# Performance work log

Hardware: AMD Instinct MI355X
Metric: run time of the kernel (lower is better)

Reference implementation:

```python
"""Hybrid bidirectional encoder block: parallel multi-head latent attention (DeepSeek-V3 style MLA,
low-rank compressed KV + decoupled rotary key) and bidirectional mLSTM matrix memory (xLSTM,
chunkwise-parallel, stabilised), merged by per-channel sigmoid gates (Griffin-style), followed by a
squared-ReLU MLP sub-layer and a final RMSNorm.

Inputs : x (BATCH, SEQ, D_MODEL) float32, positions (BATCH, SEQ) int32, per-layer parameters
         stacked on a leading DEPTH axis.
Output : (BATCH, SEQ, D_MODEL)
"""
import jax, jax.numpy as jnp
from jax import lax

D_MODEL = 1024
BATCH = 2
SEQ = 8192
DEPTH = 1

MLA_HEADS = 8
MLA_Q_LORA = 384
MLA_KV_LORA = 256
MLA_NOPE = 64
MLA_ROPE = 32
MLA_V = 64
MLA_W = MLA_HEADS * MLA_V
ROPE_THETA = 10000.0
Q_BLOCK = 128
MLSTM_HEADS = 4
MLSTM_DH = 128
MLSTM_W = MLSTM_HEADS * MLSTM_DH
MLSTM_CHUNK = 64
CONV_WIDTH = 5
D_FF = 4 * D_MODEL
NORM_EPS = 1e-6
IN_SPLITS = (MLA_Q_LORA, MLA_KV_LORA, MLA_ROPE, MLSTM_W, MLSTM_W, MLSTM_W, MLSTM_W, 4 * MLSTM_HEADS, D_MODEL, D_MODEL)
IN_COLS = MLA_Q_LORA + MLA_KV_LORA + MLA_ROPE + 4 * MLSTM_W + 4 * MLSTM_HEADS + 2 * D_MODEL


def rmsnorm(x, g):
    xf = x.astype(jnp.float32)
    y = xf * lax.rsqrt(jnp.mean(xf * xf, axis=-1, keepdims=True) + NORM_EPS)
    return (y * g.astype(jnp.float32)).astype(x.dtype)


def split_cols(h):
    outs, off = [], 0
    for w in IN_SPLITS:
        outs.append(h[..., off:off + w])
        off += w
    return outs


def rope_tables(positions):
    inv_freq = ROPE_THETA ** (-jnp.arange(0, MLA_ROPE, 2, dtype=jnp.float32) / MLA_ROPE)
    ang = positions.astype(jnp.float32)[..., None] * inv_freq
    return jnp.cos(ang), jnp.sin(ang)


def apply_rope(x, cos, sin):
    xf = x.astype(jnp.float32)
    half = xf.shape[-1] // 2
    x1, x2 = xf[..., :half], xf[..., half:]
    return jnp.concatenate([x1 * cos - x2 * sin, x2 * cos + x1 * sin], axis=-1).astype(x.dtype)


def mla_attention(q_nope, q_rope, k_nope, k_rope, v):
    B, S, H, _ = q_nope.shape
    nb = S // Q_BLOCK
    scale = (MLA_NOPE + MLA_ROPE) ** -0.5
    qn = q_nope.reshape(B, nb, Q_BLOCK, H, MLA_NOPE).swapaxes(0, 1)
    qr = q_rope.reshape(B, nb, Q_BLOCK, H, MLA_ROPE).swapaxes(0, 1)
    kn = k_nope.astype(jnp.float32)
    kr = k_rope.astype(jnp.float32)
    vf = v.astype(jnp.float32)

    def block(args):
        qn_b, qr_b = args
        s = (jnp.einsum('bqhd,bkhd->bhqk', qn_b.astype(jnp.float32), kn)
             + jnp.einsum('bqhd,bkd->bhqk', qr_b.astype(jnp.float32), kr))
        p = jax.nn.softmax(s * scale, axis=-1)
        return jnp.einsum('bhqk,bkhd->bqhd', p, vf)

    o = lax.map(block, (qn, qr))
    return o.swapaxes(0, 1).reshape(B, S, H * MLA_V).astype(v.dtype)


def mla_branch(c_q, c_kv, k_rope_raw, cos, sin, q_norm_g, w_uq, kv_norm_g, w_ukv):
    B, S, _ = c_q.shape
    q = (rmsnorm(c_q, q_norm_g) @ w_uq).reshape(B, S, MLA_HEADS, MLA_NOPE + MLA_ROPE)
    q_nope = q[..., :MLA_NOPE]
    q_rope = apply_rope(q[..., MLA_NOPE:], cos[:, :, None, :], sin[:, :, None, :])
    k_rope = apply_rope(k_rope_raw, cos, sin)
    kv = (rmsnorm(c_kv, kv_norm_g) @ w_ukv).reshape(B, S, MLA_HEADS, MLA_NOPE + MLA_V)
    k_nope, v = kv[..., :MLA_NOPE], kv[..., MLA_NOPE:]
    return mla_attention(q_nope, q_rope, k_nope, k_rope, v)


def mlstm_chunkwise(q, k, v, i_pre, f_pre):
    """Stabilised mLSTM, chunkwise-parallel, one direction (forward in time).
    q,k (B,H,S,dk) v (B,H,S,dv) i_pre,f_pre (B,H,S). Returns h (B,H,S,dv) float32."""
    B, H, S, DK = q.shape
    DV = v.shape[-1]
    L = MLSTM_CHUNK
    NC = S // L
    qc = q.astype(jnp.float32).reshape(B, H, NC, L, DK)
    kc = k.astype(jnp.float32).reshape(B, H, NC, L, DK) * (DK ** -0.5)
    vc = v.astype(jnp.float32).reshape(B, H, NC, L, DV)
    log_f = jax.nn.log_sigmoid(f_pre.astype(jnp.float32)).reshape(B, H, NC, L)
    log_i = i_pre.astype(jnp.float32).reshape(B, H, NC, L)
    b = jnp.cumsum(log_f, axis=-1)
    b_last = b[..., -1]
    w_end = b_last[..., None] - b + log_i

    def step(carry, inp):
        C, n, m = carry
        k_c, v_c, w_c, bl = inp
        m_new = jnp.maximum(bl + m, jnp.max(w_c, axis=-1))
        decay = jnp.exp(bl + m - m_new)
        w = jnp.exp(w_c - m_new[..., None])
        C_new = decay[..., None, None] * C + jnp.einsum('bhl,bhlk,bhlv->bhkv', w, k_c, v_c)
        n_new = decay[..., None] * n + jnp.einsum('bhl,bhlk->bhk', w, k_c)
        return (C_new, n_new, m_new), (C, n, m)

    init = (jnp.zeros((B, H, DK, DV), jnp.float32), jnp.zeros((B, H, DK), jnp.float32),
            jnp.zeros((B, H), jnp.float32))
    xs = (jnp.moveaxis(kc, 2, 0), jnp.moveaxis(vc, 2, 0), jnp.moveaxis(w_end, 2, 0), jnp.moveaxis(b_last, 2, 0))
    _, (C_prev, n_prev, m_prev) = lax.scan(step, init, xs)
    C_prev = jnp.moveaxis(C_prev, 0, 2)
    n_prev = jnp.moveaxis(n_prev, 0, 2)
    m_prev = jnp.moveaxis(m_prev, 0, 2)

    mask = jnp.tril(jnp.ones((L, L), dtype=bool))
    D = jnp.where(mask, b[..., :, None] - b[..., None, :] + log_i[..., None, :], -jnp.inf)
    inter_log = b + m_prev[..., None]
    m_t = jnp.maximum(inter_log, jnp.max(D, axis=-1))
    inter_w = jnp.exp(inter_log - m_t)
    qk = jnp.einsum('bhctd,bhcsd->bhcts', qc, kc) * jnp.exp(D - m_t[..., None])
    num = inter_w[..., None] * jnp.einsum('bhctk,bhckv->bhctv', qc, C_prev) + jnp.einsum('bhcts,bhcsv->bhctv', qk, vc)
    den = inter_w * jnp.einsum('bhctk,bhck->bhct', qc, n_prev) + jnp.sum(qk, axis=-1)
    h = num / jnp.maximum(jnp.abs(den), jnp.exp(-m_t))[..., None]
    return h.reshape(B, H, S, DV)


def mlstm_branch(mq, mk, mv, mo, mgates, conv_w, conv_b, ig_b, fg_b, out_norm_g):
    B, S, _ = mq.shape
    qk = jnp.concatenate([mq, mk], axis=-1)
    qk = lax.conv_general_dilated(qk, conv_w, window_strides=(1,),
                                  padding=[(CONV_WIDTH // 2, CONV_WIDTH // 2)],
                                  dimension_numbers=('NWC', 'WIO', 'NWC'),
                                  feature_group_count=2 * MLSTM_W) + conv_b
    qk = jax.nn.silu(qk)

    def heads(t):
        return t.reshape(B, S, MLSTM_HEADS, MLSTM_DH).transpose(0, 2, 1, 3)

    q, k, v = heads(qk[..., :MLSTM_W]), heads(qk[..., MLSTM_W:]), heads(mv)
    g = mgates.reshape(B, S, 2, 2, MLSTM_HEADS)
    i_pre = (g[:, :, :, 0, :] + ig_b).transpose(2, 0, 3, 1)
    f_pre = (g[:, :, :, 1, :] + fg_b).transpose(2, 0, 3, 1)
    h_fwd = mlstm_chunkwise(q, k, v, i_pre[0], f_pre[0])
    h_bwd = jnp.flip(mlstm_chunkwise(jnp.flip(q, 2), jnp.flip(k, 2), jnp.flip(v, 2),
                                     jnp.flip(i_pre[1], -1), jnp.flip(f_pre[1], -1)), 2)
    h = h_fwd + h_bwd
    h = h * lax.rsqrt(jnp.mean(h * h, axis=-1, keepdims=True) + NORM_EPS)
    h = h.transpose(0, 2, 1, 3).reshape(B, S, MLSTM_W) * out_norm_g.astype(jnp.float32)
    return (h * jax.nn.sigmoid(mo.astype(jnp.float32))).astype(mq.dtype)


def setup_inputs(seed: int = 0) -> dict:
    key = jax.random.key(seed)
    ks = jax.random.split(key, 24)

    def nrm(k, shape, fan_in):
        return jax.random.normal(k, shape, jnp.float32) * (fan_in ** -0.5)

    def gain(k, shape):
        return 1.0 + 0.02 * jax.random.normal(k, shape, jnp.float32)

    x = jax.random.normal(ks[0], (BATCH, SEQ, D_MODEL), jnp.float32)
    offset = jax.random.randint(ks[1], (BATCH, 1), 0, 1024, dtype=jnp.int32)
    positions = jnp.arange(SEQ, dtype=jnp.int32)[None, :] + offset
    fgate_base = jnp.linspace(3.0, 6.0, MLSTM_HEADS, dtype=jnp.float32)
    return {
        "x": x,
        "positions": positions,
        "norm_mix_g": gain(ks[2], (DEPTH, D_MODEL)),
        "w_in": nrm(ks[3], (DEPTH, D_MODEL, IN_COLS), D_MODEL),
        "mla_q_norm_g": gain(ks[4], (DEPTH, MLA_Q_LORA)),
        "mla_w_uq": nrm(ks[5], (DEPTH, MLA_Q_LORA, MLA_HEADS * (MLA_NOPE + MLA_ROPE)), MLA_Q_LORA),
        "mla_kv_norm_g": gain(ks[6], (DEPTH, MLA_KV_LORA)),
        "mla_w_ukv": nrm(ks[7], (DEPTH, MLA_KV_LORA, MLA_HEADS * (MLA_NOPE + MLA_V)), MLA_KV_LORA),
        "mlstm_conv_w": nrm(ks[8], (DEPTH, CONV_WIDTH, 1, 2 * MLSTM_W), CONV_WIDTH),
        "mlstm_conv_b": 0.02 * jax.random.normal(ks[9], (DEPTH, 2 * MLSTM_W), jnp.float32),
        "mlstm_igate_b": 0.1 * jax.random.normal(ks[10], (DEPTH, 2, MLSTM_HEADS), jnp.float32),
        "mlstm_fgate_b": fgate_base + 0.1 * jax.random.normal(ks[11], (DEPTH, 2, MLSTM_HEADS), jnp.float32),
        "mlstm_out_norm_g": gain(ks[12], (DEPTH, MLSTM_W)),
        "w_branch_mla": nrm(ks[13], (DEPTH, MLA_W, D_MODEL), MLA_W),
        "w_branch_mlstm": nrm(ks[14], (DEPTH, MLSTM_W, D_MODEL), MLSTM_W),
        "w_out": nrm(ks[15], (DEPTH, D_MODEL, D_MODEL), D_MODEL),
        "norm_mlp_g": gain(ks[16], (DEPTH, D_MODEL)),
        "w_mlp_up": nrm(ks[17], (DEPTH, D_MODEL, D_FF), D_MODEL),
        "w_mlp_down": nrm(ks[18], (DEPTH, D_FF, D_MODEL), D_FF),
        "norm_final_g": gain(ks[19], (D_MODEL,)),
    }


def reference(x, positions, norm_mix_g, w_in, mla_q_norm_g, mla_w_uq, mla_kv_norm_g, mla_w_ukv,
              mlstm_conv_w, mlstm_conv_b, mlstm_igate_b, mlstm_fgate_b, mlstm_out_norm_g,
              w_branch_mla, w_branch_mlstm, w_out, norm_mlp_g, w_mlp_up, w_mlp_down, norm_final_g):
    cos, sin = rope_tables(positions)
    for l in range(DEPTH):
        h = rmsnorm(x, norm_mix_g[l])
        c_q, c_kv, k_rope, mq, mk, mv, mo, mgates, gate_a, gate_b = split_cols(h @ w_in[l])
        y_attn = mla_branch(c_q, c_kv, k_rope, cos, sin, mla_q_norm_g[l], mla_w_uq[l],
                            mla_kv_norm_g[l], mla_w_ukv[l])
        y_mlstm = mlstm_branch(mq, mk, mv, mo, mgates, mlstm_conv_w[l], mlstm_conv_b[l],
                               mlstm_igate_b[l], mlstm_fgate_b[l], mlstm_out_norm_g[l])
        merged = (jax.nn.sigmoid(gate_a) * (y_attn @ w_branch_mla[l])
                  + jax.nn.sigmoid(gate_b) * (y_mlstm @ w_branch_mlstm[l]))
        x = x + merged @ w_out[l]
        u = rmsnorm(x, norm_mlp_g[l]) @ w_mlp_up[l]
        x = x + jnp.square(jax.nn.relu(u)) @ w_mlp_down[l]
    return rmsnorm(x, norm_final_g)
```

## Files before the change

### kernel.hip

```cpp
#include <hip/hip_runtime.h>
#include <hip/hip_bf16.h>
#include <cstdio>
#include <cstdint>

#ifndef PROBE_DUP
#define PROBE_DUP 0
#endif
#ifndef MK_SPLIT
#define MK_SPLIT 0
#endif

#define LAS __attribute__((address_space(3)))
#define GAS __attribute__((address_space(1)))
typedef unsigned short bf16_t;
typedef short bf16x8 __attribute__((ext_vector_type(8)));
typedef short s16x4 __attribute__((ext_vector_type(4)));
typedef float f32x4 __attribute__((ext_vector_type(4)));
typedef float f32x16 __attribute__((ext_vector_type(16)));
typedef unsigned u32x4 __attribute__((ext_vector_type(4)));
typedef unsigned u32x2 __attribute__((ext_vector_type(2)));
typedef float f32x2_t __attribute__((ext_vector_type(2)));
typedef __bf16 bf16x2_t __attribute__((ext_vector_type(2)));

constexpr int BATCH = 2, SEQ = 8192, DMODEL = 1024, M = BATCH * SEQ;
// ... 5 lines not shown

constexpr size_t MiB = 1u << 20;
constexpr size_t WS_CTL = 0, CTL_ZERO_BYTES = 128 * 1024;
constexpr size_t WS_WIN = 1 * MiB;
constexpr size_t WS_WUQ = WS_WIN + (size_t)NIN * 1024 * 2;
constexpr size_t WS_WUKV = WS_WUQ + 768 * 384 * 2;
constexpr size_t WS_WBM = 12 * MiB, WS_WBL = 13 * MiB, WS_WOUT = 14 * MiB, WS_WUP = 16 * MiB, WS_WDN = 24 * MiB;
constexpr size_t WS_ROPE = 32 * MiB;
constexpr size_t WS_SSQ = 34 * MiB;
constexpr size_t WS_SSQ1 = WS_SSQ + 24 * (size_t)M * 4;
constexpr size_t WS_SSQ2 = WS_SSQ1 + 16 * (size_t)M * 4;
constexpr size_t WS_G32 = WS_SSQ2 + 16 * (size_t)M * 4;
constexpr size_t WS_UN = WS_G32 + (size_t)M * 16 * 4;
constexpr size_t WS_BL = WS_UN + 16 * 128 * 128 * 4;
constexpr size_t WS_ML = WS_BL + 16 * 128 * 4;
constexpr size_t WS_MP = WS_ML + 16 * 128 * 4;
static_assert(WS_MP + 16 * 128 * 4 <= 40 * MiB, "misc region");
static_assert(WS_WUKV + 1024 * 256 * 2 <= WS_WBM, "weights");
constexpr size_t WS_H0 = 40 * MiB, WS_HQK = 64 * MiB, WS_HVO = 96 * MiB, WS_HG = 128 * MiB;
constexpr size_t WS_R = 192 * MiB;
constexpr size_t WS_XN = WS_R, WS_UC = WS_R, WS_QC = WS_R + 16 * MiB, WS_KC = WS_R + 32 * MiB, WS_VTG = WS_R + 48 * MiB, WS_G1 = WS_R, WS_MERGED = WS_R + 32 * MiB, WS_X1B = WS_R;
constexpr size_t WS_ACT = 40 * MiB;
constexpr size_t WS_YA = 40 * MiB;
constexpr size_t WS_YM = WS_HVO + 512 * 2;
constexpr size_t WS_END = 256 * MiB;
constexpr size_t DO_Q = 0, DO_KV = 24 * MiB, DO_KR = 56 * MiB;
constexpr int CW_BAR = 4096, CW_CNT = 16384, CW_P5 = 24576, CW_G2 = 24704, CW_G0 = 24768, CW_S3 = 24832, CW_G1 = 25920;
static_assert((CW_BAR + 3456) * 4 <= 128 * 1024 && (CW_CNT + 64 * 64) * 4 <= 128 * 1024, "control words inside the per-call memset");

__device__ __forceinline__ unsigned pk2(float lo, float hi) { f32x2_t v = {lo, hi}; bf16x2_t b = __builtin_convertvector(v, bf16x2_t); return __builtin_bit_cast(unsigned, b); }
__device__ __forceinline__ float bflo(unsigned w) { return __uint_as_float(w << 16); }
__device__ __forceinline__ float bfhi(unsigned w) { return __uint_as_float(w & 0xffff0000u); }
__device__ __forceinline__ float bf2f(bf16_t h) { return __uint_as_float((unsigned)h << 16); }
__device__ __forceinline__ float sigmoidf_(float x) { return __builtin_amdgcn_rcpf(1.f + __expf(-x)); }
__device__ __forceinline__ float dot4(f32x4 a) { return (a[0] * a[0] + a[1] * a[1]) + (a[2] * a[2] + a[3] * a[3]); }
#define LDS_WAIT() asm volatile("s_waitcnt lgkmcnt(0)" ::: "memory")
#define VM_WAIT() asm volatile("s_waitcnt vmcnt(0)" ::: "memory")

namespace pg8 {
#define PG8_LAS __attribute__((address_space(3)))
constexpr int BM = 256, BK = 64, HALF = 128, HTB = HALF * BK * 2, STAGE_BYTES = 8 * HTB, NXCD = 8, WGM = 8;
__host__ __device__ __forceinline__ int lds_byte(int r, int c) { const int st = (r >> 4) * 2 + (c >> 5), rr = r & 15, cc = c & 31, ob = rr * 64 + cc * 2; return st * 1024 + (ob ^ (((ob >> 9) & 1) << 5)); }
__host__ __device__ __forceinline__ void stage_rc(int b, int& R, int& C) { const int st = b / 1024, sb = b % 1024, swz = sb ^ (((sb >> 9) & 1) << 5); R = (st >> 1) * 16 + swz / 64; C = (st & 1) * 32 + (swz % 64) / 2; }
__host__ __device__ __forceinline__ int perm32(int rho) { const int n = rho >> 4, i = rho & 15; return 8 * (i >> 2) + 4 * n + (i & 3); }
struct Unit { int pm, pn; };
struct Gemm { const bf16_t* A; const bf16_t* Bt; int M, N, K, lda, ldb; };
struct StaticOrder {
// ... 37 lines not shown
#pragma unroll
    for (int a = 0; a < 2; ++a)
#pragma unroll
        for (int b = 0; b < 2; ++b)
#pragma unroll
            for (int m = 0; m < 4; ++m)
#pragma unroll
                for (int n = 0; n < 2; ++n) acc[a][b][m][n] = (f32x4){0.f, 0.f, 0.f, 0.f};
    bf16x8 At[4][2], B0[2][2], B1[2][2];
    const char* cA = (const char*)g.A + (size_t)cur.pm * tstepA; const char* cB = (const char*)g.Bt + (size_t)cur.pn * tstepB;
    PG8_STAGE(PG8_SB(0, 0), cB, voffB); PG8_STAGE(PG8_SB(0, 1), cB + hstepB, voffB); PG8_STAGE(PG8_SA(0, 0), cA, voffA); PG8_STAGE(PG8_SA(0, 1), cA + hstepA, voffA);
    if (wr == 1) PG8_BAR;
    PG8_WAIT_V(2); PG8_BAR;
    PG8_STAGE(PG8_SB(1, 0), cB + kstep, voffB); PG8_STAGE(PG8_SA(1, 0), cA + kstep, voffA); PG8_STAGE(PG8_SB(1, 1), cB + hstepB + kstep, voffB);
    PG8_WAIT_V(6); PG8_BAR;
    if constexpr (Epi::HAS_INIT) E.init(acc, cur, wr, wc, fr, fq);
    for (;;) {
        const bool has_next = S.next(ui + 1, nxt);
        const char* nA = has_next ? (const char*)g.A + (size_t)nxt.pm * tstepA : cA; const char* nB = has_next ? (const char*)g.Bt + (size_t)nxt.pn * tstepB : cB;
#pragma unroll 1
        for (int t = 0; t < nt; t += 2) {
            if constexpr (Epi::HAS_MID) { if (t == (nt >> 1)) { E.mid(acc, cur, wr, wc, fr, fq); PG8_SCHED; } }
            const bool last = (t == nt - 2);
            size_t d1 = 0, d2 = 0; if constexpr (Epi::HAS_A2) { d1 = (t + 1 >= (nt >> 1)) ? E.a2delta : 0; d2 = (t + 2 >= (nt >> 1)) ? E.a2delta : 0; }
            const char* a1 = cA + (size_t)(t + 1) * kstep + d1;
            const char* a2 = last ? nA : cA + (size_t)(t + 2) * kstep + d2; const char* b2 = last ? nB : cB + (size_t)(t + 2) * kstep;
            const char* a3 = a2 + kstep; const char* b3 = b2 + kstep;
            PG8_LDB(B0, 0, 0); PG8_LDB(B1, 0, 1); PG8_SCHED; PG8_LDA(At, 0, 0); PG8_STAGE(PG8_SA(1, 1), a1 + hstepA, voffA);
            PG8_WAIT_V(8); PG8_WAIT_L(0); PG8_BAR; PG8_MMA(0, 0, At, B0); PG8_MMA(0, 1, At, B1); PG8_BAR; PG8_SCHED;
            PG8_LDA(At, 0, 1); PG8_STAGE(PG8_SB(0, 0), b2, voffB); PG8_STAGE(PG8_SB(0, 1), b2 + hstepB, voffB); PG8_STAGE(PG8_SA(0, 0), a2, voffA);
            PG8_WAIT_V(8); PG8_WAIT_L(0); PG8_BAR; PG8_MMA(1, 0, At, B0); PG8_MMA(1, 1, At, B1); PG8_BAR; PG8_SCHED;
            PG8_LDB(B0, 1, 0); PG8_LDB(B1, 1, 1); PG8_SCHED; PG8_LDA(At, 1, 0); PG8_STAGE(PG8_SA(0, 1), a2 + hstepA, voffA);
            PG8_WAIT_V(8); PG8_WAIT_L(0); PG8_BAR; PG8_MMA(0, 0, At, B0); PG8_MMA(0, 1, At, B1); PG8_BAR; PG8_SCHED;
            PG8_LDA(At, 1, 1); PG8_STAGE(PG8_SB(1, 0), b3, voffB); PG8_STAGE(PG8_SB(1, 1), b3 + hstepB, voffB); PG8_STAGE(PG8_SA(1, 0), a3, voffA);
            PG8_WAIT_V(8); PG8_WAIT_L(0); PG8_BAR; PG8_MMA(1, 0, At, B0); PG8_MMA(1, 1, At, B1); PG8_BAR; PG8_SCHED;
        }
        if (wr == 0) PG8_BAR;
        if constexpr (Epi::HAS_PREP) { E.prep(cur, lds + STAGE_BYTES + 1024, tid); PG8_WAIT_L(0); PG8_BAR; }
        if constexpr (Epi::FINAL) E.fused(acc, cur, wr, wc, fr, fq, lds + STAGE_BYTES + 1024, tid);
        else E(acc, cur, wr, wc, fr, fq, lds + STAGE_BYTES + 1024);
        if (!has_next) break;
#pragma unroll
        for (int a = 0; a < 2; ++a)
#pragma unroll
            for (int b = 0; b < 2; ++b)
#pragma unroll
                for (int m = 0; m < 4; ++m)
#pragma unroll
                    for (int n = 0; n < 2; ++n) acc[a][b][m][n] = (f32x4){0.f, 0.f, 0.f, 0.f};
// ... 8 lines not shown
#undef PG8_STAGE
#undef PG8_LDA
#undef PG8_LDB
#undef PG8_MMA
#undef PG8_WAIT_V
#undef PG8_WAIT_L
#undef PG8_BAR
#undef PG8_SCHED
}
}

#define EPI_ROWS_BEGIN  _Pragma("unroll") for (int ai = 0; ai < 2; ++ai) _Pragma("unroll") for (int m = 0; m < 4; ++m) { const int row = row0 + ai * 128 + m * 16;
#define EPI_ROWS_END    asm volatile("" ::: "memory"); }
#define EPI_HALF_BEGIN  _Pragma("unroll") for (int ai = 0; ai < 2; ++ai) {
#define EPI_HALF_END    asm volatile("" ::: "memory"); }
#define EPI_M_LOOP      _Pragma("unroll") for (int m = 0; m < 4; ++m) { const int row = row0 + ai * 128 + m * 16;
__device__ __forceinline__ u32x4 pack8(f32x4 v0, f32x4 v1) { u32x4 w; w.x = pk2(v0[0], v0[1]); w.y = pk2(v0[2], v0[3]); w.z = pk2(v1[0], v1[1]); w.w = pk2(v1[2], v1[3]); return w; }
__device__ __forceinline__ void unpack8(u32x4 w, f32x4& v0, f32x4& v1) { v0 = (f32x4){bflo(w.x), bfhi(w.x), bflo(w.y), bfhi(w.y)}; v1 = (f32x4){bflo(w.z), bfhi(w.z), bflo(w.w), bfhi(w.w)}; }
typedef f32x4 acc_t[2][2][4][2];
__device__ __forceinline__ void st8wt(void* p, u32x2 v) { asm volatile("global_store_dwordx2 %0, %1, off sc1" :: "v"(p), "v"(v) : "memory"); }
__device__ __forceinline__ void st16wt(void* p, u32x4 v) { asm volatile("global_store_dwordx4 %0, %1, off sc1\n\ts_nop 2" :: "v"(p), "v"(v) : "memory"); }

struct EpiIn {
    static constexpr bool HAS_PREP = false, FINAL = false, HAS_MID = false, HAS_INIT = false, HAS_A2 = false;
    bf16_t *H0, *HQK, *HVO, *HG; float* SSQ; float* G32;
    __device__ __forceinline__ void operator()(const acc_t& acc, const pg8::Unit& u, int wr, int wc, int fr, int fq, LAS unsigned char* tab) const {
        bf16_t* base; int ld, ct; const int pn = u.pn;
        if (pn < 3) { base = H0; ld = 768; ct = pn * 256; }
        else if (pn < 7) { base = HQK; ld = 1024; ct = (pn - 3) * 256; }
        else if (pn < 11) { base = HVO; ld = 1024; ct = (pn - 7) * 256; }
        else { base = HG; ld = 2048; ct = (pn - 11) * 256; }
        const int row0 = u.pm * 256 + wr * 64 + fr, col0 = ct + wc * 32 + 8 * fq;
        EPI_ROWS_BEGIN
            bf16_t* rp = base + (size_t)row * ld + col0;
#pragma unroll
            for (int bj = 0; bj < 2; ++bj) {
                const f32x4 v0 = acc[ai][bj][m][0], v1 = acc[ai][bj][m][1];
                *(u32x4*)(rp + bj * 128) = pack8(v0, v1);
                if (pn < 3) {
                    float s = dot4(v0) + dot4(v1); s += __shfl_xor(s, 16); s += __shfl_xor(s, 32);
                    if (fq == 0 && !(pn == 2 && bj == 1)) SSQ[(size_t)((pn * 2 + bj) * 4 + wc) * M + row] = s;
                    if (pn == 2 && bj == 1 && wc == 1 && fq < 2) { float* gp = G32 + (size_t)row * 16 + 8 * fq; *(f32x4*)gp = v0; *(f32x4*)(gp + 4) = v1; }
                }
            }
        EPI_ROWS_END
    }
};
struct EpiQ {
    static constexpr bool HAS_PREP = true, FINAL = false, HAS_MID = false, HAS_INIT = false, HAS_A2 = false;
    bf16_t* Q; const float* SSQ; const float* ROPE;
    __device__ __forceinline__ void prep(const pg8::Unit& u, LAS unsigned char* tab, int tid) const {
        if (tid < 256) { const int row = u.pm * 256 + tid; float ss = 0.f;
#pragma unroll
            for (int p = 0; p < 12; ++p) ss += SSQ[(size_t)p * M + row];
            ((LAS float*)tab)[tid] = rsqrtf(ss * (1.f / 384.f) + NORM_EPS) * (0.10206207261596575f * 1.4426950408889634f); }
    }
    __device__ __forceinline__ void operator()(const acc_t& acc, const pg8::Unit& u, int wr, int wc, int fr, int fq, LAS unsigned char* tab) const {
        const int row0 = u.pm * 256 + wr * 64 + fr, col0 = u.pn * 256 + wc * 32 + 8 * fq;
        EPI_HALF_BEGIN
            f32x4 rc[4][2], rs[4][2];
            EPI_M_LOOP
#pragma unroll
                for (int bj = 0; bj < 2; ++bj) { const int d = (col0 + bj * 128) % 96; rc[m][bj] = f32x4{}; rs[m][bj] = f32x4{};
                    if (d >= 64) { const int j0 = (d - 64) >> 1; rc[m][bj] = *(const f32x4*)(ROPE + (size_t)row * 32 + j0); rs[m][bj] = *(const f32x4*)(ROPE + (size_t)row * 32 + 16 + j0); } } }
            EPI_M_LOOP
                const float rstd = ((const LAS float*)tab)[row - u.pm * 256];
#pragma unroll
                for (int bj = 0; bj < 2; ++bj) {
                    const int col = col0 + bj * 128, d = col % 96;
                    f32x4 v0 = acc[ai][bj][m][0] * rstd, v1 = acc[ai][bj][m][1] * rstd;
                    if (d >= 64) { const f32x4 c = rc[m][bj], s = rs[m][bj]; const f32x4 o0 = v0 * c - v1 * s, o1 = v1 * c + v0 * s; v0 = o0; v1 = o1; }
                    *(u32x4*)(Q + (size_t)row * 768 + col) = pack8(v0, v1);
                } }
        EPI_HALF_END
    }
};
struct EpiKV {
    static constexpr bool HAS_PREP = true, FINAL = false, HAS_MID = false, HAS_INIT = false, HAS_A2 = false;
    bf16_t* KV; const float* SSQ;
    __device__ __forceinline__ void prep(const pg8::Unit& u, LAS unsigned char* tab, int tid) const {
        if (tid < 256) { const int row = u.pm * 256 + tid; float ss = 0.f;
#pragma unroll
            for (int p = 12; p < 20; ++p) ss += SSQ[(size_t)p * M + row];
            ((LAS float*)tab)[tid] = rsqrtf(ss * (1.f / 256.f) + NORM_EPS); }
    }
    __device__ __forceinline__ void operator()(const acc_t& acc, const pg8::Unit& u, int wr, int wc, int fr, int fq, LAS unsigned char* tab) const {
        const int row0 = u.pm * 256 + wr * 64 + fr, col0 = u.pn * 256 + wc * 32 + 8 * fq;
        EPI_ROWS_BEGIN
            const float rstd = ((const LAS float*)tab)[row - u.pm * 256];
#pragma unroll
            for (int bj = 0; bj < 2; ++bj) {
                const int col = col0 + bj * 128;
                *(u32x4*)(KV + (size_t)row * 1024 + col) = pack8(acc[ai][bj][m][0] * rstd, acc[ai][bj][m][1] * rstd);
            }
        EPI_ROWS_END
    }
};
struct EpiMergeF {
    static constexpr bool HAS_PREP = false, FINAL = false, HAS_MID = true, HAS_INIT = false, HAS_A2 = true;
    bf16_t* MG; const bf16_t* HG; size_t a2delta;
    __device__ __forceinline__ void mid(acc_t& acc, const pg8::Unit& u, int wr, int wc, int fr, int fq) const {
        int lane_ = threadIdx.x & 63; asm volatile("" : "+v"(lane_));
        const int row0 = u.pm * 256 + wr * 64 + (lane_ & 15), col0 = u.pn * 256 + wc * 32 + 8 * (lane_ >> 4);
#pragma unroll
        for (int ai = 0; ai < 2; ++ai)
#pragma unroll
            for (int mp = 0; mp < 2; ++mp) {
                u32x4 ga[2][2], gb[2][2];
#pragma unroll
                for (int mm = 0; mm < 2; ++mm) { const int row = row0 + ai * 128 + (2 * mp + mm) * 16;
#pragma unroll
                    for (int bj = 0; bj < 2; ++bj) { ga[mm][bj] = __builtin_nontemporal_load((const u32x4*)(HG + (size_t)row * 2048 + col0 + bj * 128)); gb[mm][bj] = *(const u32x4*)(HG + (size_t)row * 2048 + 1024 + col0 + bj * 128); } }
#pragma unroll
                for (int mm = 0; mm < 2; ++mm) { const int m = 2 * mp + mm;
#pragma unroll
                    for (int bj = 0; bj < 2; ++bj) { f32x4 a0, a1, b0, b1; unpack8(ga[mm][bj], a0, a1); unpack8(gb[mm][bj], b0, b1);
#pragma unroll
                        for (int e = 0; e < 4; ++e) {
                            acc[ai][bj][m][0][e] *= (1.f + __expf(fminf(-b0[e], 60.f))) * __builtin_amdgcn_rcpf(1.f + __expf(fminf(-a0[e], 60.f)));
                            acc[ai][bj][m][1][e] *= (1.f + __expf(fminf(-b1[e], 60.f))) * __builtin_amdgcn_rcpf(1.f + __expf(fminf(-a1[e], 60.f))); } } }
                asm volatile("" ::: "memory");
            }
    }
    __device__ __forceinline__ void operator()(const acc_t& acc, const pg8::Unit& u, int wr, int wc, int fr, int fq, LAS unsigned char* tab) const {
        const int row0 = u.pm * 256 + wr * 64 + fr, col0 = u.pn * 256 + wc * 32 + 8 * fq;
        EPI_HALF_BEGIN
            u32x4 gb[4][2];
            EPI_M_LOOP
#pragma unroll
                for (int bj = 0; bj < 2; ++bj) gb[m][bj] = __builtin_nontemporal_load((const u32x4*)(HG + (size_t)row * 2048 + 1024 + col0 + bj * 128)); }
            EPI_M_LOOP
#pragma unroll
                for (int bj = 0; bj < 2; ++bj) { f32x4 b0, b1; unpack8(gb[m][bj], b0, b1);
                    f32x4 v0 = acc[ai][bj][m][0], v1 = acc[ai][bj][m][1];
#pragma unroll
                    for (int e = 0; e < 4; ++e) { v0[e] *= __builtin_amdgcn_rcpf(1.f + __expf(fminf(-b0[e], 60.f))); v1[e] *= __builtin_amdgcn_rcpf(1.f + __expf(fminf(-b1[e], 60.f))); }
                    *(u32x4*)(MG + (size_t)row * 1024 + col0 + bj * 128) = pack8(v0, v1);
                } }
        EPI_HALF_END
    }
};
struct EpiRes {
    static constexpr bool HAS_PREP = false, FINAL = false, HAS_MID = false, HAS_INIT = true, HAS_A2 = false;
    const float* X; float* Y; bf16_t* YB; float* SSQ; bool early;
    __device__ __forceinline__ void init(acc_t& acc, const pg8::Unit& u, int wr, int wc, int fr, int fq) const {
        if (!early) return;
        int lane_ = threadIdx.x & 63; asm volatile("" : "+v"(lane_));
        const int row0 = u.pm * 256 + wr * 64 + (lane_ & 15), col0 = u.pn * 256 + wc * 32 + 8 * (lane_ >> 4);
#pragma unroll
        for (int ai = 0; ai < 2; ++ai)
#pragma unroll
            for (int m = 0; m < 4; ++m) { const int row = row0 + ai * 128 + m * 16;
#pragma unroll
                for (int bj = 0; bj < 2; ++bj) { const size_t off = (size_t)row * 1024 + col0 + bj * 128;
                    acc[ai][bj][m][0] = __builtin_nontemporal_load((const f32x4*)(X + off)); acc[ai][bj][m][1] = __builtin_nontemporal_load((const f32x4*)(X + off + 4)); } }
    }
    __device__ __forceinline__ void operator()(const acc_t& acc, const pg8::Unit& u, int wr, int wc, int fr, int fq, LAS unsigned char* tab) const {
        const int row0 = u.pm * 256 + wr * 64 + fr, col0 = u.pn * 256 + wc * 32 + 8 * fq;
        EPI_HALF_BEGIN
            f32x4 xa[4][2][2];
            EPI_M_LOOP
#pragma unroll
                for (int bj = 0; bj < 2; ++bj) { const size_t off = (size_t)row * 1024 + col0 + bj * 128; xa[m][bj][0] = f32x4{}; xa[m][bj][1] = f32x4{};
                    if (!early) { xa[m][bj][0] = __builtin_nontemporal_load((const f32x4*)(X + off)); xa[m][bj][1] = __builtin_nontemporal_load((const f32x4*)(X + off + 4)); } } }
            EPI_M_LOOP
                float s = 0.f;
#pragma unroll
                for (int bj = 0; bj < 2; ++bj) {
                    const size_t off = (size_t)row * 1024 + col0 + bj * 128;
                    const f32x4 v0 = xa[m][bj][0] + acc[ai][bj][m][0], v1 = xa[m][bj][1] + acc[ai][bj][m][1];
                    if (Y) { *(f32x4*)(Y + off) = v0; *(f32x4*)(Y + off + 4) = v1; }
                    if (YB) *(u32x4*)(YB + off) = pack8(v0, v1);
                    s += dot4(v0) + dot4(v1);
                }
                s += __shfl_xor(s, 16); s += __shfl_xor(s, 32);
                if (fq == 0) SSQ[(size_t)(u.pn * 4 + wc) * M + row] = s; }
        EPI_HALF_END
    }
};
struct EpiUp {
    static constexpr bool HAS_PREP = true, FINAL = false, HAS_MID = false, HAS_INIT = false, HAS_A2 = false;
    bf16_t* ACT; const float* SSQ1;
    __device__ __forceinline__ void prep(const pg8::Unit& u, LAS unsigned char* tab, int tid) const {
        if (tid < 256) { const int row = u.pm * 256 + tid; float ss = 0.f;
#pragma unroll
            for (int p = 0; p < 16; ++p) ss += SSQ1[(size_t)p * M + row];
            ((LAS float*)tab)[tid] = rsqrtf(ss * (1.f / 1024.f) + NORM_EPS); }
    }
    __device__ __forceinline__ void operator()(const acc_t& acc, const pg8::Unit& u, int wr, int wc, int fr, int fq, LAS unsigned char* tab) const {
        const int row0 = u.pm * 256 + wr * 64 + fr, col0 = u.pn * 256 + wc * 32 + 8 * fq;
        EPI_ROWS_BEGIN
            const float rstd = ((const LAS float*)tab)[row - u.pm * 256];
#pragma unroll
            for (int bj = 0; bj < 2; ++bj) {
                f32x4 v0 = acc[ai][bj][m][0] * rstd, v1 = acc[ai][bj][m][1] * rstd;
#pragma unroll
                for (int e = 0; e < 4; ++e) { const float a = fmaxf(v0[e], 0.f), b = fmaxf(v1[e], 0.f); v0[e] = a * a; v1[e] = b * b; }
                st16wt(ACT + (size_t)row * DFF + col0 + bj * 128, pack8(v0, v1));
            }
        EPI_ROWS_END
    }
};

struct EpiFinal {
    static constexpr bool HAS_PREP = false, FINAL = true, HAS_MID = false, HAS_INIT = false, HAS_A2 = false;
    const bf16_t* XB; float* Y; const float* gfin; float* SLAB; unsigned* cnt;
    __device__ __forceinline__ void operator()(const acc_t&, const pg8::Unit&, int, int, int, int, LAS unsigned char*) const {}
    __device__ __forceinline__ void fused(acc_t& acc, const pg8::Unit& u, int wr, int wc, int fr, int fq, LAS unsigned char* tab, int tid) const {
        LAS float* PT = (LAS float*)tab;
        LAS float* RS = PT + 1024;
        const int row0 = u.pm * 256 + wr * 64 + fr, col0 = u.pn * 256 + wc * 32 + 8 * fq;
        EPI_HALF_BEGIN
            u32x4 xb[4][2];
            EPI_M_LOOP
#pragma unroll
                for (int bj = 0; bj < 2; ++bj) xb[m][bj] = __builtin_nontemporal_load((const u32x4*)(XB + (size_t)row * 1024 + col0 + bj * 128)); }
            EPI_M_LOOP
                float s = 0.f;
#pragma unroll
                for (int bj = 0; bj < 2; ++bj) {
                    { f32x4 x0, x1; unpack8(xb[m][bj], x0, x1); acc[ai][bj][m][0] += x0; acc[ai][bj][m][1] += x1; }
                    s += dot4(acc[ai][bj][m][0]) + dot4(acc[ai][bj][m][1]);
                }
                s += __shfl_xor(s, 16); s += __shfl_xor(s, 32);
                if (fq == 0) PT[(row - u.pm * 256) * 4 + wc] = s; }
        EPI_HALF_END
        asm volatile("s_waitcnt lgkmcnt(0)" ::: "memory"); __builtin_amdgcn_s_barrier(); asm volatile("" ::: "memory");
        if (tid < 256) { const f32x4 p = *(const LAS f32x4*)(PT + tid * 4);
// ... 550 lines not shown
        unsigned nloc = b.st[0], nx = b.st[1];
        if (nloc == 0u) { xcd_barrier_complete(bar, b.x, nloc, nx); b.st[0] = nloc; b.st[1] = nx; }
        const unsigned old = xb_add(&bar[XB_XSUB(b.x)], 1u);
        const unsigned gen = old / nloc;
        if (old + 1u == (gen + 1u) * nloc) {
            __builtin_amdgcn_fence(__ATOMIC_RELEASE, "agent");
            asm volatile("s_waitcnt vmcnt(0)" ::: "memory");
            const unsigned og = xb_add(&bar[XB_TOP], 1u);
            const unsigned tg = og / nx;
            if (og + 1u == (tg + 1u) * nx) xb_add(&bar[XB_TOPGEN], 1u);
            else XB_SPIN(xb_ld(&bar[XB_TOPGEN]) == tg, bar);
            __builtin_amdgcn_fence(__ATOMIC_ACQUIRE, "agent");
            xb_add(&bar[XB_XGEN(b.x)], 1u);
            asm volatile("s_waitcnt vmcnt(0)" ::: "memory");
        } else {
            XB_SPIN(xb_ld(&bar[XB_XGEN(b.x)]) == gen, bar);
            __builtin_amdgcn_fence(__ATOMIC_ACQUIRE, "agent");
            asm volatile("s_waitcnt vmcnt(0)" ::: "memory");
        }
    }
    __syncthreads();
}

__device__ __forceinline__ void xcd_local_barrier(const XcdBarrier& b) {
    asm volatile("s_waitcnt vmcnt(0)" ::: "memory");
    __syncthreads();
    if (threadIdx.x == 0) {
        unsigned* bar = b.bar;
        __builtin_amdgcn_s_waitcnt(0);
        const unsigned nloc = b.st[0];
        const unsigned old = xb_add(&bar[XB_XSUB(b.x)], 1u);
        const unsigned gen = old / nloc;
        if (old + 1u == (gen + 1u) * nloc) { xb_add(&bar[XB_XGEN(b.x)], 1u); }
        else { XB_SPIN(xb_ld(&bar[XB_XGEN(b.x)]) == gen, bar); }
        __builtin_amdgcn_fence(__ATOMIC_ACQUIRE, "agent");
        asm volatile("s_waitcnt vmcnt(0)" ::: "memory");
    }
    __syncthreads();
}

__device__ __forceinline__ void xcd_local_barrier_post(const XcdBarrier& b, unsigned* gcnt) {
    asm volatile("s_waitcnt vmcnt(0)" ::: "memory");
    __syncthreads();
    if (threadIdx.x == 0) {
        unsigned* bar = b.bar;
        __builtin_amdgcn_s_waitcnt(0);
        const unsigned nloc = b.st[0];
        const unsigned old = xb_add(&bar[XB_XSUB(b.x)], 1u);
        const unsigned gen = old / nloc;
        if (old + 1u == (gen + 1u) * nloc) {
            xb_add(&bar[XB_XGEN(b.x)], 1u);
            __builtin_amdgcn_fence(__ATOMIC_RELEASE, "agent"); asm volatile("s_waitcnt vmcnt(0)" ::: "memory");
            (void)xb_add(gcnt, 1u);
        } else { XB_SPIN(xb_ld(&bar[XB_XGEN(b.x)]) == gen, bar); }
        __builtin_amdgcn_fence(__ATOMIC_ACQUIRE, "agent");
        asm volatile("s_waitcnt vmcnt(0)" ::: "memory");
    }
    __syncthreads();
}
// ... 50 lines not shown
    P.w_out = (const float*)args.in[15]; P.g_mlp = (const float*)args.in[16]; P.w_up = (const float*)args.in[17]; P.w_dn = (const float*)args.in[18]; P.g_fin = (const float*)args.in[19]; \
    P.out = args.out; P.ws = args.ws; \
    P.WinT = (bf16_t*)(ws + WS_WIN); P.WuqT = (bf16_t*)(ws + WS_WUQ); P.WukvT = (bf16_t*)(ws + WS_WUKV); P.WbmT = (bf16_t*)(ws + WS_WBM); P.WblT = (bf16_t*)(ws + WS_WBL); \
    P.WoutT = (bf16_t*)(ws + WS_WOUT); P.WupT = (bf16_t*)(ws + WS_WUP); P.WdnT = (bf16_t*)(ws + WS_WDN); \
    P.ROPE = (float*)(ws + WS_ROPE); P.SSQ = (float*)(ws + WS_SSQ); P.SSQ1 = (float*)(ws + WS_SSQ1); P.SSQ2 = (float*)(ws + WS_SSQ2); P.G32 = (float*)(ws + WS_G32); \
    P.UN = (float*)(ws + WS_UN); P.BL = (float*)(ws + WS_BL); P.ML = (float*)(ws + WS_ML); P.MP = (float*)(ws + WS_MP); \
    P.H0 = (bf16_t*)(ws + WS_H0); P.HQK = (bf16_t*)(ws + WS_HQK); P.HVO = (bf16_t*)(ws + WS_HVO); P.HG = (bf16_t*)(ws + WS_HG); \
    P.XN = (bf16_t*)(ws + WS_XN); P.UC = (bf16_t*)(ws + WS_UC); P.QC = (bf16_t*)(ws + WS_QC); P.KC = (bf16_t*)(ws + WS_KC); P.VTG = (bf16_t*)(ws + WS_VTG); P.G1 = (bf16_t*)(ws + WS_G1); P.MERGED = (bf16_t*)(ws + WS_MERGED); P.X1B = (bf16_t*)(ws + WS_X1B); \
    P.ACT = (bf16_t*)(ws + WS_ACT); P.YA = (bf16_t*)(ws + WS_YA); P.YM = (bf16_t*)(ws + WS_YM); \
    P.Q = (bf16_t*)((unsigned char*)args.out + DO_Q); P.KV = (bf16_t*)((unsigned char*)args.out + DO_KV); P.KR = (bf16_t*)((unsigned char*)args.out + DO_KR);

__global__ void __launch_bounds__(NWAVES * 64, 2) mk_fwd(Args args) {
    extern __shared__ __attribute__((aligned(16))) unsigned char lds_raw[];
    LAS unsigned char* lds = (LAS unsigned char*)lds_raw;
    const int tid = threadIdx.x, lane = tid & 63, wave = __builtin_amdgcn_readfirstlane(tid >> 6);
    const int G = gridDim.x; const int bx = blockIdx.x; const int vcu = (G % 8 == 0) ? (bx % 8) * (G / 8) + bx / 8 : bx;
    unsigned char* ws = args.ws;
    volatile LAS unsigned* MISC = (volatile LAS unsigned*)(lds + MISC_OFF);
    { int t0_ = tid; asm volatile("" : "+v"(t0_)); for (int u = t0_; u < (LDS_BYTES - 131072) / 4; u += NWAVES * 64) ((LAS unsigned*)(lds + 131072))[u] = 0u; }
    __syncthreads();
#if !MK_SPLIT
    XcdBarrier bar = xcd_barrier_post((unsigned*)(ws + WS_CTL) + CW_BAR, MISC + 8);
#define SEAM(k) do { if (IN((k) + 1)) xcd_barrier(bar); } while (0)
#define SEAML(k) do { if (IN((k) + 1)) { if (MISC[12]) xcd_local_barrier(bar); else xcd_barrier(bar); } } while (0)
#else
#define SEAM(k) do { } while (0)
#define SEAML(k) do { } while (0)
#endif
    const int lo = args.ph_lo, hi = args.ph_hi;
#ifndef PH_MASK
#define PH_MASK 0x3ff
#endif
#define IN(k) (((PH_MASK >> (k)) & 1) && lo <= (k) && (k) < hi)
    const int gw = vcu * NWAVES + wave, NGW = G * NWAVES;

    if (IN(0)) { MKP();
#pragma unroll 1
      for (int rep = 0; rep < ((PROBE_DUP & 16) ? 2 : 1); ++rep) {
        constexpr int I_IN = (1024 / 32) * ((IN_COLS + 63) / 64), I_UQ = (384 / 32) * (768 / 64), I_UKV = (256 / 32) * (1024 / 64), I_BM = (512 / 32) * (1024 / 64), I_BL = I_BM,
                      I_OUT = (1024 / 32) * (1024 / 64), I_UP = (1024 / 32) * (4096 / 64), I_DN = (4096 / 32) * (1024 / 64);
        constexpr int NITEMS = I_IN + I_UQ + I_UKV + I_BM + I_BL + I_OUT + I_UP + I_DN;
        constexpr int NEARLY = I_IN + I_UQ + I_UKV;
#pragma unroll 1
      for (int stage = 0; stage < 2; ++stage) {
#pragma unroll 1
            for (int it = (stage ? NEARLY : 0) + gw; it < (stage ? NITEMS : NEARLY); it += NGW) {
                int r = it; const float* W; const float* gn = nullptr; bf16_t* WT; int K_, N_, mode = 0, ldw = 0;
// ... 75 lines not shown
            const u32x2 a = *(const u32x2*)(P.H0 + (size_t)m * 768 + 640 + 4 * gq), bb = *(const u32x2*)(P.H0 + (size_t)m * 768 + 656 + 4 * gq);
            const f32x4 x1 = (f32x4){bflo(a.x), bfhi(a.x), bflo(a.y), bfhi(a.y)}, x2 = (f32x4){bflo(bb.x), bfhi(bb.x), bflo(bb.y), bfhi(bb.y)};
            const f32x4 c = *(const f32x4*)(P.ROPE + (size_t)m * 32 + 4 * gq), s = *(const f32x4*)(P.ROPE + (size_t)m * 32 + 16 + 4 * gq);
            *(u32x4*)(P.KR + (size_t)m * 32 + 8 * gq) = pack8(x1 * c - x2 * s, x2 * c + x1 * s); }
        __syncthreads();
      }
#if !MK_SPLIT
        if (MISC[12]) count_wait((unsigned*)(ws + WS_CTL) + CW_G1, MISC[9]);
#endif
#pragma unroll 1
        for (int rep = 0; rep < ((PROBE_DUP & 2) ? 2 : 1); ++rep)
        if (P2M & 8) for (int unit = vcu; unit < 256; unit += G) mlstm_pass1_unit(P, lds, unit >> 7, (unit >> 5) & 3, unit & 31, tid);
#if !MK_SPLIT
        if (MISC[12]) { if (IN(3)) xcd_local_barrier_post(bar, (unsigned*)(ws + WS_CTL) + CW_G2); }
        else
#endif
        SEAM(2);
    }
    if (IN(3)) { MKP(); mlstm_pass2(P, lds, vcu, G, tid);
#if !MK_SPLIT
        if (MISC[12]) {
            asm volatile("s_waitcnt vmcnt(0)" ::: "memory"); __syncthreads();
            if (tid == 0) (void)xb_add((unsigned*)(ws + WS_CTL) + CW_S3 + 64 * (bx & 7), 1u);
        } else
#endif
        SEAM(3); }
    if (IN(4)) { MKP();
#if !MK_SPLIT
        if (MISC[12]) count_wait((unsigned*)(ws + WS_CTL) + CW_S3 + 64 * (bx & 7), MISC[8]);
#endif
#pragma unroll 1
        for (int rep = 0; rep < ((PROBE_DUP & 512) ? 2 : 1); ++rep)
        for (int unit = vcu; unit < 256; unit += G) mlstm_pass3_unit(P, lds, unit >> 7, (unit >> 5) & 3, unit & 31, tid);
#if !MK_SPLIT
        if (MISC[12]) count_wait((unsigned*)(ws + WS_CTL) + CW_G2, MISC[9]);
#endif
#pragma unroll 1
        for (int rep = 0; rep < ((PROBE_DUP & 1) ? 2 : 1); ++rep)
#pragma unroll 1
        for (int i = 0; i < 2 * ((512 + 2 * G - 1) / (2 * G)); ++i) { const int un = (i >> 1) * 2 * G + vcu * 2 + (i & 1); if (un >= 512) break;
            const int bh = un >> 5, qb = un & 31, b = bh >> 3, h = bh & 7; const long rowb = (long)b * SEQ;
            att::attn_unit(P.Q + (rowb + qb * 256) * 768 + h * 96, P.KV + rowb * 1024 + h * 128, P.KR + rowb * 32, P.YA + (rowb + qb * 256) * 1024 + h * 64, lds); }
        __syncthreads();
        SEAM(4);
    }
    if (IN(5)) { MKP();
      {
        { pg8::Gemm g{P.YA, P.WbmT, M, 1024, 1024, 1024, 1024}; pg8::StaticOrder S; S.init(M, 1024, G, bx); EpiMergeF E{P.MERGED, P.HG, (size_t)((const char*)P.HVO - (const char*)P.YA)};
          pg8::gemm_phase<EpiMergeF, pg8::StaticOrder>(lds, g, S, E); }
      }
#if !MK_SPLIT
        if (IN(6) && MISC[12]) { asm volatile("s_waitcnt vmcnt(0)" ::: "memory"); __syncthreads(); if (tid == 0) (void)xb_add((unsigned*)(ws + WS_CTL) + CW_P5, 1u); }
#endif
        SEAML(5);
    }
    if (IN(6)) { MKP();
        pg8::Gemm g{P.MERGED, P.WoutT, M, 1024, 1024, 1024, 1024}; pg8::StaticOrder S; S.init(M, 1024, G, bx); EpiRes E{P.x, (G == 256) ? nullptr : P.out, P.X1B, P.SSQ1, true};
#pragma unroll 1
        for (int rep = 0; rep < ((PROBE_DUP & 128) ? 2 : 1); ++rep)
        pg8::gemm_phase<EpiRes, pg8::StaticOrder>(lds, g, S, E);
        SEAML(6);
#if !MK_SPLIT
        if (IN(7) && MISC[12]) { if (tid == 0) { unsigned* c5_ = (unsigned*)(ws + WS_CTL) + CW_P5; unsigned sp_ = 0;
              while (xb_ld(c5_) < (unsigned)G) { __builtin_amdgcn_s_sleep(2); if (++sp_ > (1u << 22)) break; }
              __builtin_amdgcn_fence(__ATOMIC_ACQUIRE, "agent"); asm volatile("s_waitcnt vmcnt(0)" ::: "memory"); }
          __syncthreads(); }
#endif
    }
    if (IN(7)) { MKP();
        pg8::Gemm g{P.X1B, P.WupT, M, DFF, 1024, 1024, 1024}; pg8::StaticOrder S; S.init(M, DFF, G, bx); EpiUp E{P.ACT, P.SSQ1};
#pragma unroll 1
// ... 56 lines not shown
```

Before: 959.0 us.

## Reorder attention before mLSTM pass3 and colocate YM with YA buffer

Places the mLSTM output (YM) directly next to the attention output (YA) in one contiguous buffer, so the merge GEMM no longer needs the A2 pointer-delta switch in its K loop. Moves the G2 wait to the end of mLSTM pass2 and runs attention units before pass3, so attention work can overlap the S3 counter wait instead of sitting behind it. Also drops the acquire fence on local barriers except at the last seam. The reordering and the dropped acquire fences rely on the counter waits alone for correct memory visibility, which could expose ordering hazards.

```diff
diff --git a/kernel.hip b/kernel.hip
--- a/kernel.hip
+++ b/kernel.hip
@@ -51,7 +51,7 @@
 constexpr size_t WS_XN = WS_R, WS_UC = WS_R, WS_QC = WS_R + 16 * MiB, WS_KC = WS_R + 32 * MiB, WS_VTG = WS_R + 48 * MiB, WS_G1 = WS_R, WS_MERGED = WS_R + 32 * MiB, WS_X1B = WS_R;
 constexpr size_t WS_ACT = 40 * MiB;
 constexpr size_t WS_YA = 40 * MiB;
-constexpr size_t WS_YM = WS_HVO + 512 * 2;
+constexpr size_t WS_YM = WS_YA + 512 * 2;
 constexpr size_t WS_END = 256 * MiB;
 constexpr size_t DO_Q = 0, DO_KV = 24 * MiB, DO_KR = 56 * MiB;
 constexpr int CW_BAR = 4096, CW_CNT = 16384, CW_P5 = 24576, CW_G2 = 24704, CW_G0 = 24768, CW_S3 = 24832, CW_G1 = 25920;
@@ -135,9 +135,8 @@
         for (int t = 0; t < nt; t += 2) {
             if constexpr (Epi::HAS_MID) { if (t == (nt >> 1)) { E.mid(acc, cur, wr, wc, fr, fq); PG8_SCHED; } }
             const bool last = (t == nt - 2);
-            size_t d1 = 0, d2 = 0; if constexpr (Epi::HAS_A2) { d1 = (t + 1 >= (nt >> 1)) ? E.a2delta : 0; d2 = (t + 2 >= (nt >> 1)) ? E.a2delta : 0; }
-            const char* a1 = cA + (size_t)(t + 1) * kstep + d1;
-            const char* a2 = last ? nA : cA + (size_t)(t + 2) * kstep + d2; const char* b2 = last ? nB : cB + (size_t)(t + 2) * kstep;
+            const char* a1 = cA + (size_t)(t + 1) * kstep;
+            const char* a2 = last ? nA : cA + (size_t)(t + 2) * kstep; const char* b2 = last ? nB : cB + (size_t)(t + 2) * kstep;
             const char* a3 = a2 + kstep; const char* b3 = b2 + kstep;
             PG8_LDB(B0, 0, 0); PG8_LDB(B1, 0, 1); PG8_SCHED; PG8_LDA(At, 0, 0); PG8_STAGE(PG8_SA(1, 1), a1 + hstepA, voffA);
             PG8_WAIT_V(8); PG8_WAIT_L(0); PG8_BAR; PG8_MMA(0, 0, At, B0); PG8_MMA(0, 1, At, B1); PG8_BAR; PG8_SCHED;
@@ -192,7 +191,7 @@
 __device__ __forceinline__ void st16wt(void* p, u32x4 v) { asm volatile("global_store_dwordx4 %0, %1, off sc1\n\ts_nop 2" :: "v"(p), "v"(v) : "memory"); }
 
 struct EpiIn {
-    static constexpr bool HAS_PREP = false, FINAL = false, HAS_MID = false, HAS_INIT = false, HAS_A2 = false;
+    static constexpr bool HAS_PREP = false, FINAL = false, HAS_MID = false, HAS_INIT = false;
     bf16_t *H0, *HQK, *HVO, *HG; float* SSQ; float* G32;
     __device__ __forceinline__ void operator()(const acc_t& acc, const pg8::Unit& u, int wr, int wc, int fr, int fq, LAS unsigned char* tab) const {
         bf16_t* base; int ld, ct; const int pn = u.pn;
@@ -217,7 +216,7 @@
     }
 };
 struct EpiQ {
-    static constexpr bool HAS_PREP = true, FINAL = false, HAS_MID = false, HAS_INIT = false, HAS_A2 = false;
+    static constexpr bool HAS_PREP = true, FINAL = false, HAS_MID = false, HAS_INIT = false;
     bf16_t* Q; const float* SSQ; const float* ROPE;
     __device__ __forceinline__ void prep(const pg8::Unit& u, LAS unsigned char* tab, int tid) const {
         if (tid < 256) { const int row = u.pm * 256 + tid; float ss = 0.f;
@@ -246,7 +245,7 @@
     }
 };
 struct EpiKV {
-    static constexpr bool HAS_PREP = true, FINAL = false, HAS_MID = false, HAS_INIT = false, HAS_A2 = false;
+    static constexpr bool HAS_PREP = true, FINAL = false, HAS_MID = false, HAS_INIT = false;
     bf16_t* KV; const float* SSQ;
     __device__ __forceinline__ void prep(const pg8::Unit& u, LAS unsigned char* tab, int tid) const {
         if (tid < 256) { const int row = u.pm * 256 + tid; float ss = 0.f;
@@ -267,8 +266,8 @@
     }
 };
 struct EpiMergeF {
-    static constexpr bool HAS_PREP = false, FINAL = false, HAS_MID = true, HAS_INIT = false, HAS_A2 = true;
-    bf16_t* MG; const bf16_t* HG; size_t a2delta;
+    static constexpr bool HAS_PREP = false, FINAL = false, HAS_MID = true, HAS_INIT = false;
+    bf16_t* MG; const bf16_t* HG;
     __device__ __forceinline__ void mid(acc_t& acc, const pg8::Unit& u, int wr, int wc, int fr, int fq) const {
         int lane_ = threadIdx.x & 63; asm volatile("" : "+v"(lane_));
         const int row0 = u.pm * 256 + wr * 64 + (lane_ & 15), col0 = u.pn * 256 + wc * 32 + 8 * (lane_ >> 4);
@@ -311,7 +310,7 @@
     }
 };
 struct EpiRes {
-    static constexpr bool HAS_PREP = false, FINAL = false, HAS_MID = false, HAS_INIT = true, HAS_A2 = false;
+    static constexpr bool HAS_PREP = false, FINAL = false, HAS_MID = false, HAS_INIT = true;
     const float* X; float* Y; bf16_t* YB; float* SSQ; bool early;
     __device__ __forceinline__ void init(acc_t& acc, const pg8::Unit& u, int wr, int wc, int fr, int fq) const {
         if (!early) return;
@@ -349,7 +348,7 @@
     }
 };
 struct EpiUp {
-    static constexpr bool HAS_PREP = true, FINAL = false, HAS_MID = false, HAS_INIT = false, HAS_A2 = false;
+    static constexpr bool HAS_PREP = true, FINAL = false, HAS_MID = false, HAS_INIT = false;
     bf16_t* ACT; const float* SSQ1;
     __device__ __forceinline__ void prep(const pg8::Unit& u, LAS unsigned char* tab, int tid) const {
         if (tid < 256) { const int row = u.pm * 256 + tid; float ss = 0.f;
@@ -373,7 +372,7 @@
 };
 
 struct EpiFinal {
-    static constexpr bool HAS_PREP = false, FINAL = true, HAS_MID = false, HAS_INIT = false, HAS_A2 = false;
+    static constexpr bool HAS_PREP = false, FINAL = true, HAS_MID = false, HAS_INIT = false;
     const bf16_t* XB; float* Y; const float* gfin; float* SLAB; unsigned* cnt;
     __device__ __forceinline__ void operator()(const acc_t&, const pg8::Unit&, int, int, int, int, LAS unsigned char*) const {}
     __device__ __forceinline__ void fused(acc_t& acc, const pg8::Unit& u, int wr, int wc, int fr, int fq, LAS unsigned char* tab, int tid) const {
@@ -970,7 +969,7 @@
     __syncthreads();
 }
 
-__device__ __forceinline__ void xcd_local_barrier(const XcdBarrier& b) {
+__device__ __forceinline__ void xcd_local_barrier(const XcdBarrier& b, bool acq = true) {
     asm volatile("s_waitcnt vmcnt(0)" ::: "memory");
     __syncthreads();
     if (threadIdx.x == 0) {
@@ -981,8 +980,7 @@
         const unsigned gen = old / nloc;
         if (old + 1u == (gen + 1u) * nloc) { xb_add(&bar[XB_XGEN(b.x)], 1u); }
         else { XB_SPIN(xb_ld(&bar[XB_XGEN(b.x)]) == gen, bar); }
-        __builtin_amdgcn_fence(__ATOMIC_ACQUIRE, "agent");
-        asm volatile("s_waitcnt vmcnt(0)" ::: "memory");
+        if (acq) { __builtin_amdgcn_fence(__ATOMIC_ACQUIRE, "agent"); asm volatile("s_waitcnt vmcnt(0)" ::: "memory"); }
     }
     __syncthreads();
 }
@@ -1079,7 +1077,7 @@
 #if !MK_SPLIT
     XcdBarrier bar = xcd_barrier_post((unsigned*)(ws + WS_CTL) + CW_BAR, MISC + 8);
 #define SEAM(k) do { if (IN((k) + 1)) xcd_barrier(bar); } while (0)
-#define SEAML(k) do { if (IN((k) + 1)) { if (MISC[12]) xcd_local_barrier(bar); else xcd_barrier(bar); } } while (0)
+#define SEAML(k) do { if (IN((k) + 1)) { if (MISC[12]) xcd_local_barrier(bar, (k) == 7); else xcd_barrier(bar); } } while (0)
 #else
 #define SEAM(k) do { } while (0)
 #define SEAML(k) do { } while (0)
@@ -1201,19 +1199,11 @@
         if (MISC[12]) {
             asm volatile("s_waitcnt vmcnt(0)" ::: "memory"); __syncthreads();
             if (tid == 0) (void)xb_add((unsigned*)(ws + WS_CTL) + CW_S3 + 64 * (bx & 7), 1u);
+            count_wait((unsigned*)(ws + WS_CTL) + CW_G2, MISC[9]);
         } else
 #endif
         SEAM(3); }
     if (IN(4)) { MKP();
-#if !MK_SPLIT
-        if (MISC[12]) count_wait((unsigned*)(ws + WS_CTL) + CW_S3 + 64 * (bx & 7), MISC[8]);
-#endif
-#pragma unroll 1
-        for (int rep = 0; rep < ((PROBE_DUP & 512) ? 2 : 1); ++rep)
-        for (int unit = vcu; unit < 256; unit += G) mlstm_pass3_unit(P, lds, unit >> 7, (unit >> 5) & 3, unit & 31, tid);
-#if !MK_SPLIT
-        if (MISC[12]) count_wait((unsigned*)(ws + WS_CTL) + CW_G2, MISC[9]);
-#endif
 #pragma unroll 1
         for (int rep = 0; rep < ((PROBE_DUP & 1) ? 2 : 1); ++rep)
 #pragma unroll 1
@@ -1221,11 +1211,17 @@
             const int bh = un >> 5, qb = un & 31, b = bh >> 3, h = bh & 7; const long rowb = (long)b * SEQ;
             att::attn_unit(P.Q + (rowb + qb * 256) * 768 + h * 96, P.KV + rowb * 1024 + h * 128, P.KR + rowb * 32, P.YA + (rowb + qb * 256) * 1024 + h * 64, lds); }
         __syncthreads();
+#if !MK_SPLIT
+        if (MISC[12]) count_wait((unsigned*)(ws + WS_CTL) + CW_S3 + 64 * (bx & 7), MISC[8]);
+#endif
+#pragma unroll 1
+        for (int rep = 0; rep < ((PROBE_DUP & 512) ? 2 : 1); ++rep)
+        for (int unit = vcu; unit < 256; unit += G) mlstm_pass3_unit(P, lds, unit >> 7, (unit >> 5) & 3, unit & 31, tid);
         SEAM(4);
     }
     if (IN(5)) { MKP();
       {
-        { pg8::Gemm g{P.YA, P.WbmT, M, 1024, 1024, 1024, 1024}; pg8::StaticOrder S; S.init(M, 1024, G, bx); EpiMergeF E{P.MERGED, P.HG, (size_t)((const char*)P.HVO - (const char*)P.YA)};
+        { pg8::Gemm g{P.YA, P.WbmT, M, 1024, 1024, 1024, 1024}; pg8::StaticOrder S; S.init(M, 1024, G, bx); EpiMergeF E{P.MERGED, P.HG};
           pg8::gemm_phase<EpiMergeF, pg8::StaticOrder>(lds, g, S, E); }
       }
 #if !MK_SPLIT
```

Result: no change. 958.4 us (-0.1%).
